# Kernel optimization log

Hardware: AMD Instinct MI355X
Metric: run time of the kernel (lower is better)

Reference implementation:

```python
import jax, jax.numpy as jnp
from jax import lax

D_MODEL = 1024
BATCH = 16
SEQ = 256
DEPTH = 2
DEC_BATCH = 2
DEC_SEQ = 4096
PAST_LEN = 256

GRID_W = 64
N_EVEN = (DEPTH + 1) // 2
N_ODD = DEPTH // 2
EPS = 1e-6
H_A = 4
DH_A = D_MODEL // 8
W_A = H_A * DH_A
CHUNK_A = 128
FORGET_BIAS = 3.0
HQ_B = 8
HKV_B = 2
G_B = HQ_B // HKV_B
DH_B = D_MODEL // 16
W_B = HQ_B * DH_B
QBLOCK = 128
ROPE_THETA = 10000.0
H_C = 16
DH_C = D_MODEL // 16
W_C = H_C * DH_C
WIN_R_MAX = 8
WIN_C = 16
EVEN_SIZES = (W_A, W_A, W_A, W_A, 4 * H_A, W_B, HKV_B * DH_B, HKV_B * DH_B, W_A + W_B)
IN_EVEN = 4 * W_A + 4 * H_A + W_B + 2 * HKV_B * DH_B + W_A + W_B
IN_ODD = 4 * W_C


def offsets(sizes):
    out, acc = [], 0
    for s in sizes[:-1]:
        acc += s
        out.append(acc)
    return out


def rmsnorm(x, g):
    xf = x.astype(jnp.float32)
    y = xf * lax.rsqrt(jnp.mean(xf * xf, axis=-1, keepdims=True) + EPS)
    return (y * g.astype(jnp.float32)).astype(x.dtype)


def modulation(cvec, w, b):
    m = jnp.dot(jax.nn.silu(cvec), w) + b
    return jnp.split(m, 3, axis=-1)


def to_heads(a, n):
    B, T, _ = a.shape
    return a.reshape(B, T, n, -1).transpose(0, 2, 1, 3)


def from_heads(a):
    B, H, T, D = a.shape
    return a.transpose(0, 2, 1, 3).reshape(B, T, H * D)


def axial_rope_tables(n_tok):
    t = jnp.arange(n_tok)
    row = (t // GRID_W).astype(jnp.float32)
    col = (t % GRID_W).astype(jnp.float32)
    quarter = DH_B // 4
    freqs = ROPE_THETA ** (-jnp.arange(quarter, dtype=jnp.float32) / quarter)
    ang_r = row[:, None] * freqs
    ang_c = col[:, None] * freqs
    return (jnp.cos(ang_r), jnp.sin(ang_r), jnp.cos(ang_c), jnp.sin(ang_c))


def rope_half(x, cos, sin):
    x1, x2 = jnp.split(x, 2, axis=-1)
    return jnp.concatenate([x1 * cos - x2 * sin, x1 * sin + x2 * cos], axis=-1)


def axial_rope(x, tables):
    cos_r, sin_r, cos_c, sin_c = (t.astype(x.dtype) for t in tables)
    xr, xc = jnp.split(x, 2, axis=-1)
    return jnp.concatenate([rope_half(xr, cos_r, sin_r), rope_half(xc, cos_c, sin_c)], axis=-1)


def mlstm_scan(q, k, v, ig, fg, C0, n0, m0):
    f32 = jnp.float32
    B, H, T, Dh = q.shape
    L = CHUNK_A
    nc = T // L

    def chunks(a):
        a = a.reshape(B, H, nc, L, *a.shape[3:])
        return jnp.moveaxis(a, 2, 0)

    qc = chunks(q.astype(f32))
    kc = chunks(k.astype(f32) * Dh ** -0.5)
    vc = chunks(v.astype(f32))
    logf = chunks(jax.nn.log_sigmoid(fg.astype(f32)))
    logi = chunks(ig.astype(f32))
    causal = jnp.tril(jnp.ones((L, L), dtype=bool))

    def step(carry, xs):
        C, n, m = carry
        qj, kj, vj, lf, li = xs
        b = jnp.cumsum(lf, axis=-1)
        Dm = jnp.where(causal, b[..., :, None] - b[..., None, :] + li[..., None, :], -jnp.inf)
        m_inter = b + m[..., None]
        m_t = jnp.maximum(m_inter, jnp.max(Dm, axis=-1))
        w_inter = jnp.exp(m_inter - m_t)
        P = jnp.exp(Dm - m_t[..., None]) * jnp.einsum('bhld,bhsd->bhls', qj, kj)
        num = w_inter[..., None] * jnp.einsum('bhvk,bhlk->bhlv', C, qj) + jnp.einsum('bhls,bhsv->bhlv', P, vj)
        den = w_inter * jnp.einsum('bhk,bhlk->bhl', n, qj) + jnp.sum(P, axis=-1)
        h = num / jnp.maximum(jnp.abs(den), jnp.exp(-m_t))[..., None]
        bL = b[..., -1]
        g = bL[..., None] - b + li
        m_new = jnp.maximum(bL + m, jnp.max(g, axis=-1))
        a_st = jnp.exp(bL + m - m_new)
        wk = jnp.exp(g - m_new[..., None])
        C_new = a_st[..., None, None] * C + jnp.einsum('bhs,bhsv,bhsk->bhvk', wk, vj, kj)
        n_new = a_st[..., None] * n + jnp.einsum('bhs,bhsk->bhk', wk, kj)
        return (C_new, n_new, m_new), h

    (C, n, m), hs = lax.scan(step, (C0.astype(f32), n0.astype(f32), m0.astype(f32)), (qc, kc, vc, logf, logi))
    h = jnp.moveaxis(hs, 0, 2).reshape(B, H, T, Dh)
    return h, C, n, m


def block_attend(q, k, v):
    B, KV, G, T, D = q.shape
    nb = T // QBLOCK
    scale = D ** -0.5
    qb = jnp.moveaxis(q.reshape(B, KV, G, nb, QBLOCK, D), 3, 0)

    def blk(qi):
        s = jnp.einsum('bkgqd,bksd->bkgqs', qi, k).astype(jnp.float32) * scale
        p = jax.nn.softmax(s, axis=-1).astype(v.dtype)
        return jnp.einsum('bkgqs,bksd->bkgqd', p, v)

    o = lax.map(blk, qb)
    return jnp.moveaxis(o, 0, 3).reshape(B, KV, G, T, D)


def na_attend(q, k, v, kc, vc, rpb):
    B, H, T, D = q.shape
    rows = T // GRID_W
    wr = min(WIN_R_MAX, rows)
    scale = D ** -0.5
    qg = q.reshape(B, H, rows, GRID_W, D)
    kg = k.reshape(B, H, rows, GRID_W, D)
    vg = v.reshape(B, H, rows, GRID_W, D)
    col = jnp.arange(GRID_W)
    cs = jnp.clip(col - WIN_C // 2, 0, GRID_W - WIN_C)
    col_idx = cs[:, None] + jnp.arange(WIN_C)[None, :]
    rpb_cols = rpb[:, :, col_idx - col[:, None] + WIN_C - 1]

    def row_fn(args):
        r, q_r = args
        rs = jnp.clip(r - wr // 2, 0, rows - wr)
        k_win = lax.dynamic_slice_in_dim(kg, rs, wr, axis=2)[:, :, :, col_idx, :]
        v_win = lax.dynamic_slice_in_dim(vg, rs, wr, axis=2)[:, :, :, col_idx, :]
        bias = rpb_cols[:, rs + jnp.arange(wr) - r + WIN_R_MAX - 1]
        s_loc = (jnp.einsum('bhcd,bhrcwd->bhcrw', q_r, k_win).astype(jnp.float32) * scale
                 + jnp.transpose(bias, (0, 2, 1, 3))[None].astype(jnp.float32))
        s_ctx = jnp.einsum('bhcd,bhpd->bhcp', q_r, kc).astype(jnp.float32) * scale
        p = jax.nn.softmax(jnp.concatenate([s_loc.reshape(B, H, GRID_W, wr * WIN_C), s_ctx], axis=-1), axis=-1)
        p_loc = p[..., :wr * WIN_C].reshape(B, H, GRID_W, wr, WIN_C).astype(v.dtype)
        p_ctx = p[..., wr * WIN_C:].astype(v.dtype)
        return jnp.einsum('bhcrw,bhrcwd->bhcd', p_loc, v_win) + jnp.einsum('bhcp,bhpd->bhcd', p_ctx, vc)

    o = lax.map(row_fn, (jnp.arange(rows), jnp.moveaxis(qg, 2, 0)))
    return jnp.moveaxis(o, 0, 2).reshape(B, H, T, D)


def even_mixer(h, w_in, b_gates, g_hn, g_q, g_k, w_out, st_fwd, st_bwd, kv_ctx, rope):
    B, T, _ = h.shape
    p = jnp.einsum('btd,dn->btn', h, w_in)
    qa, ka, va, oa, gates, qb, kb, vb, z = jnp.split(p, offsets(EVEN_SIZES), axis=-1)
    qa, ka, va, oa = (to_heads(a, H_A) for a in (qa, ka, va, oa))
    g4 = (gates + b_gates).reshape(B, T, 4, H_A).transpose(2, 0, 3, 1)
    ig_f, fg_f, ig_b, fg_b = g4[0], g4[1], g4[2], g4[3]
    rev = lambda a: jnp.flip(a, axis=2)
    h_f, C_f, n_f, m_f = mlstm_scan(qa, ka, va, ig_f, fg_f, *st_fwd)
    h_b, C_b, n_b, m_b = mlstm_scan(rev(qa), rev(ka), rev(va), rev(ig_b), rev(fg_b), *st_bwd)
    ha = rmsnorm(h_f + rev(h_b), g_hn.reshape(H_A, 1, DH_A)) * jax.nn.sigmoid(oa.astype(jnp.float32))
    ha = from_heads(ha.astype(h.dtype))
    qb = rmsnorm(to_heads(qb, HQ_B), g_q)
    kb = rmsnorm(to_heads(kb, HKV_B), g_k)
    vb = to_heads(vb, HKV_B)
    if rope is not None:
        qb = axial_rope(qb, rope)
        kb_pos = axial_rope(kb, rope)
    else:
        kb_pos = kb
    if kv_ctx is None:
        k_all, v_all = kb_pos, vb
    else:
        k_all = jnp.concatenate([kb_pos, kv_ctx[0].astype(kb.dtype)], axis=2)
        v_all = jnp.concatenate([vb, kv_ctx[1].astype(vb.dtype)], axis=2)
    hb = block_attend(qb.reshape(B, HKV_B, G_B, T, DH_B), k_all, v_all).reshape(B, HQ_B, T, DH_B)
    y = jnp.concatenate([ha, from_heads(hb)], axis=-1) * jax.nn.silu(z)
    y = jnp.einsum('btn,nd->btd', y, w_out)
    ctx_tensors = (jnp.stack([C_f, C_b], axis=1), jnp.stack([n_f, n_b], axis=1), jnp.stack([m_f, m_b], axis=1), kb, vb)
    return y, ctx_tensors


def odd_mixer(h, w_in, rpb, w_out, kv_ctx):
    p = jnp.einsum('btd,dn->btn', h, w_in)
    q, k, v, z = jnp.split(p, 4, axis=-1)
    q, k, v = (to_heads(a, H_C) for a in (q, k, v))
    if kv_ctx is None:
        o = block_attend(q[:, :, None], k, v)[:, :, 0]
    else:
        o = na_attend(q, k, v, kv_ctx[0].astype(k.dtype), kv_ctx[1].astype(v.dtype), rpb)
    y = jnp.einsum('btn,nd->btd', from_heads(o) * jax.nn.silu(z), w_out)
    return y, (k, v)


def setup_inputs(seed: int = 0) -> dict:
    key = jax.random.key(seed)
    ks = jax.random.split(key, 32)
    nrm = lambda k, shape, s=1.0: s * jax.random.normal(k, shape, jnp.float32)
    gate_offset = jnp.tile(jnp.repeat(jnp.array([0.0, FORGET_BIAS], jnp.float32), H_A), 2)
    return {
        'x_prompt': nrm(ks[0], (BATCH, SEQ, D_MODEL)),
        'x_sample': nrm(ks[1], (DEC_BATCH, DEC_SEQ, D_MODEL)),
        'state_mlstm_C': nrm(ks[2], (DEC_BATCH, N_EVEN, 2, H_A, DH_A, DH_A), 0.1),
        'state_mlstm_n': nrm(ks[3], (DEC_BATCH, N_EVEN, 2, H_A, DH_A), 0.1),
        'state_mlstm_m': nrm(ks[4], (DEC_BATCH, N_EVEN, 2, H_A)),
        'cache_gqa_k': nrm(ks[5], (DEC_BATCH, N_EVEN, HKV_B, PAST_LEN, DH_B)),
        'cache_gqa_v': nrm(ks[6], (DEC_BATCH, N_EVEN, HKV_B, PAST_LEN, DH_B)),
        'cache_na_k': nrm(ks[7], (DEC_BATCH, N_ODD, H_C, PAST_LEN, DH_C)),
        'cache_na_v': nrm(ks[8], (DEC_BATCH, N_ODD, H_C, PAST_LEN, DH_C)),
        'c': nrm(ks[9], (DEC_BATCH, D_MODEL)),
        'c_ctx': nrm(ks[10], (D_MODEL,)),
        'w_mod': nrm(ks[11], (DEPTH, D_MODEL, 3 * D_MODEL), 0.5 * D_MODEL ** -0.5),
        'b_mod': nrm(ks[12], (DEPTH, 3 * D_MODEL), 0.01),
        'g_pre': 1.0 + nrm(ks[13], (DEPTH, D_MODEL), 0.05),
        'g_post': 1.0 + nrm(ks[14], (DEPTH, D_MODEL), 0.05),
        'w_in_ab': nrm(ks[15], (N_EVEN, D_MODEL, IN_EVEN), D_MODEL ** -0.5),
        'b_gates_ab': gate_offset + nrm(ks[16], (N_EVEN, 4 * H_A), 0.1),
        'g_hnorm_a': 1.0 + nrm(ks[17], (N_EVEN, W_A), 0.05),
        'g_qnorm_b': 1.0 + nrm(ks[18], (N_EVEN, DH_B), 0.05),
        'g_knorm_b': 1.0 + nrm(ks[19], (N_EVEN, DH_B), 0.05),
        'w_out_ab': nrm(ks[20], (N_EVEN, W_A + W_B, D_MODEL), (W_A + W_B) ** -0.5),
        'w_in_c': nrm(ks[21], (N_ODD, D_MODEL, IN_ODD), D_MODEL ** -0.5),
        'rpb_c': nrm(ks[22], (N_ODD, H_C, 2 * WIN_R_MAX - 1, 2 * WIN_C - 1), 0.1),
        'w_out_c': nrm(ks[23], (N_ODD, W_C, D_MODEL), W_C ** -0.5),
    }


def reference(x_prompt, x_sample, state_mlstm_C, state_mlstm_n, state_mlstm_m, cache_gqa_k, cache_gqa_v,
# ... rest of the reference not shown
```

## Files before the change

kernel.hip:

```cpp
#include <hip/hip_runtime.h>
#include <hip/hip_cooperative_groups.h>
#include <cstdio>
#include <cstdint>
namespace cg = cooperative_groups;

#define LAS __attribute__((address_space(3)))
#define DI __device__ __forceinline__
typedef unsigned short bf16_t;
typedef short bf16x8 __attribute__((ext_vector_type(8)));
typedef short s16x4 __attribute__((ext_vector_type(4)));
typedef float f32x4 __attribute__((ext_vector_type(4)));
typedef float f32x2 __attribute__((ext_vector_type(2)));
typedef float f32x16 __attribute__((ext_vector_type(16)));
typedef unsigned u32x4 __attribute__((ext_vector_type(4)));
typedef unsigned u32x2 __attribute__((ext_vector_type(2)));
typedef __bf16 bf16x2_t __attribute__((ext_vector_type(2)));

constexpr int DM = 1024, MP = 4096, MS = 8192, MROWS = 12288, NP = 4096;
constexpr float EPS = 1e-6f;
constexpr float LOG2E = 1.4426950408889634f;
constexpr float QSCALE = 0.125f * LOG2E;
constexpr int C_QA = 0, C_KA = 512, C_VA = 1024, C_OA = 1536, C_G = 2048, C_QB = 2064, C_KB = 2576, C_VB = 2704, C_Z = 2832, C_END = 3856;
constexpr size_t O_YP = 0, O_YS = 4194304, O_C = 12582912, O_N = 14680064, O_M = 14696448, O_GK = 14696576, O_GV = 15220864, O_NK = 15745152, O_NV = 19939456;
constexpr size_t MiB = 1u << 20;
// ... 823 lines not shown
        const f32x4 sc = *(const f32x4*)(SC + ((size_t)qrow * 8 + h * 2 + dir) * 4);
        const float mx = fmaxf(m, sc[2]);
        const float u_t = -mx, w_inter = expf(m - mx), flo = expf(-(sc[1] + mx));
        f32x16 a0, a1;
#pragma unroll
        for (int i = 0; i < 16; ++i) { a0[i] = 0.f; a1[i] = 0.f; }
        const LAS unsigned char* Cp = CL + dir * ML_ARR + (vh * 64 + l32) * ML_PITCH + 16 * half;
#pragma unroll
        for (int s = 0; s < 8; ++s) {
            const bf16x8 A0 = *(const LAS bf16x8*)(Cp + 32 * s);
            const bf16x8 A1 = *(const LAS bf16x8*)(Cp + 32 * ML_PITCH + 32 * s);
            a0 = MFMA32(A0, qf[s], a0); a1 = MFMA32(A1, qf[s], a1);
        }
#pragma unroll
        for (int i = 0; i < 16; ++i) { a0[i] *= w_inter; a1[i] *= w_inter; }
        float dq = 0.f;
#pragma unroll
        for (int s = 0; s < 8; ++s)
#pragma unroll
            for (int e = 0; e < 8; ++e) dq += bf2f((unsigned short)qf[s][e]) * nL[dir * 128 + 16 * s + 8 * half + e];
        dq += __shfl_xor(dq, 32);
        float rsum = 0.f;
        const int st_lo = dir ? wt : 0, st_hi = dir ? 3 : wt;
        for (int st = st_lo; st <= st_hi; ++st) {
            f32x16 S;
#pragma unroll
            for (int i = 0; i < 16; ++i) S[i] = 0.f;
            const LAS unsigned char* Kp = KL + (st * 32 + l32) * ML_PITCH + 16 * half;
#pragma unroll
            for (int s = 0; s < 8; ++s) { const bf16x8 A = *(const LAS bf16x8*)(Kp + 32 * s); S = MFMA32(A, qf[s], S); }
#pragma unroll
            for (int i = 0; i < 16; ++i) {
                const int sl = st * 32 + crow(i, half);
                const bool valid = dir ? (sl >= tl) : (sl <= tl);
                const float dcy = __expf(u_t + aL[dir * 128 + sl]);
                const float p = valid ? S[i] * dcy : 0.f;
                S[i] = p; rsum += p;
            }
            const bf16x8 pf0 = pack8(S[0], S[1], S[2], S[3], S[4], S[5], S[6], S[7]);
            const bf16x8 pf1 = pack8(S[8], S[9], S[10], S[11], S[12], S[13], S[14], S[15]);
            const LAS unsigned char* Vp = VL + (vh * 64 + l32) * ML_PITCH + (st * 32 + 8 * half) * 2;
            {
                const bf16x8 A0 = *(const LAS bf16x8*)(Vp), A1 = *(const LAS bf16x8*)(Vp + 32 * ML_PITCH);
                a0 = MFMA32(A0, pf0, a0); a1 = MFMA32(A1, pf0, a1);
                const bf16x8 B0 = *(const LAS bf16x8*)(Vp + 32), B1 = *(const LAS bf16x8*)(Vp + 32 * ML_PITCH + 32);
                a0 = MFMA32(B0, pf1, a0); a1 = MFMA32(B1, pf1, a1);
            }
        }
        rsum += __shfl_xor(rsum, 32);
        const float den = w_inter * dq + rsum;
        const float inv = 1.f / fmaxf(fabsf(den), flo);
#pragma unroll
        for (int i = 0; i < 16; ++i) { hs0[i] += a0[i] * inv; hs1[i] += a1[i] * inv; }
    }
    float ssq = 0.f;
#pragma unroll
    for (int i = 0; i < 16; ++i) ssq += hs0[i] * hs0[i] + hs1[i] * hs1[i];
    ssq += __shfl_xor(ssq, 32);
    if (half == 0) ssqL[w * 32 + l32] = ssq;
    __syncthreads();
    const float tot = ssq + ssqL[(w ^ 4) * 32 + l32];
    const float rn = rsqrtf(tot * (1.f / 128.f) + EPS);
    {
        LAS float* ht = (LAS float*)lds;
#pragma unroll
        for (int vt = 0; vt < 2; ++vt)
#pragma unroll
            for (int i = 0; i < 16; ++i) ht[tl * 129 + vh * 64 + vt * 32 + crow(i, half)] = (vt == 0 ? hs0[i] : hs1[i]) * rn;
        __syncthreads();
#pragma unroll
        for (int j = 0; j < 4; ++j) {
            const int idx = tid + 512 * j, row = idx >> 4, pc = idx & 15, col = h * 128 + pc * 8;
            const bf16_t* prow = P + (size_t)(R0 + row) * NP;
            const u32x4 oa = *(const u32x4*)(prow + C_OA + col), zz = *(const u32x4*)(prow + C_Z + col);
            const f32x4 g0 = *(const f32x4*)(ghn + col), g1 = *(const f32x4*)(ghn + col + 4);
            const LAS float* sp = ht + row * 129 + pc * 8;
            u32x4 ov;
            ov.x = cvtpk(sp[0] * g0[0] * sigmf(__uint_as_float(oa.x << 16)) * __uint_as_float(zz.x << 16), sp[1] * g0[1] * sigmf(__uint_as_float(oa.x & 0xffff0000u)) * __uint_as_float(zz.x & 0xffff0000u));
            ov.y = cvtpk(sp[2] * g0[2] * sigmf(__uint_as_float(oa.y << 16)) * __uint_as_float(zz.y << 16), sp[3] * g0[3] * sigmf(__uint_as_float(oa.y & 0xffff0000u)) * __uint_as_float(zz.y & 0xffff0000u));
            ov.z = cvtpk(sp[4] * g1[0] * sigmf(__uint_as_float(oa.z << 16)) * __uint_as_float(zz.z << 16), sp[5] * g1[1] * sigmf(__uint_as_float(oa.z & 0xffff0000u)) * __uint_as_float(zz.z & 0xffff0000u));
            ov.w = cvtpk(sp[6] * g1[2] * sigmf(__uint_as_float(oa.w << 16)) * __uint_as_float(zz.w << 16), sp[7] * g1[3] * sigmf(__uint_as_float(oa.w & 0xffff0000u)) * __uint_as_float(zz.w & 0xffff0000u));
            if (usewt) wt16(wtd, Yg + (size_t)(R0 + row) * DM + col, ov); else *(u32x4*)(Yg + (size_t)(R0 + row) * DM + col) = ov;
        }
    }
    if (pcnt) asm volatile("s_waitcnt vmcnt(0)" ::: "memory");
    __syncthreads();
    if (pcnt && tid == 0) __hip_atomic_fetch_add(pcnt + 16 * (R0 >> 8), 1u, __ATOMIC_RELAXED, __HIP_MEMORY_SCOPE_AGENT);
}

DI void transpose_item(const float* W, int K, int N, bf16_t* WT, LAS float* scr, int item, int lane) {
    const int nblk = (N + 31) / 32, kb = item / nblk, nb = item % nblk, k0 = 64 * kb, n0 = 32 * nb;
    const int nn = n0 + (lane & 31);
    float tv[32];
#pragma unroll
    for (int i = 0; i < 32; ++i) { const int kk = 2 * i + (lane >> 5); tv[i] = (nn < N) ? W[(size_t)(k0 + kk) * N + nn] : 0.f; }
#pragma unroll
    for (int i = 0; i < 32; ++i) { const int kk = 2 * i + (lane >> 5); scr[kk * 33 + (lane & 31)] = tv[i]; }
    asm volatile("s_waitcnt lgkmcnt(0)" ::: "memory");
    const int c = lane & 7;
#pragma unroll
    for (int j = 0; j < 4; ++j) { const int n = (lane >> 3) + 8 * j; const LAS float* s = scr + (8 * c) * 33 + n;
        u32x4 o; o.x = cvtpk(s[0 * 33], s[1 * 33]); o.y = cvtpk(s[2 * 33], s[3 * 33]); o.z = cvtpk(s[4 * 33], s[5 * 33]); o.w = cvtpk(s[6 * 33], s[7 * 33]);
        *(u32x4*)(WT + (size_t)(n0 + n) * K + k0 + 8 * c) = o; }
    asm volatile("s_waitcnt lgkmcnt(0)" ::: "memory");
}

template <int NR>
DI void prenorm_rows(const float* const (&xrow)[NR], const float* gpre, const float* const (&md)[NR], bf16_t* const (&orow)[NR], int lane) {
    f32x4 v[NR][4];
#pragma unroll
    for (int r = 0; r < NR; ++r)
#pragma unroll
        for (int j = 0; j < 4; ++j) v[r][j] = *(const f32x4*)(xrow[r] + 4 * lane + 256 * j);
#pragma unroll
    for (int r = 0; r < NR; ++r) {
        float s = 0.f;
#pragma unroll
        for (int j = 0; j < 4; ++j) s += (v[r][j].x * v[r][j].x + v[r][j].y * v[r][j].y) + (v[r][j].z * v[r][j].z + v[r][j].w * v[r][j].w);
        const float rr = rsqrtf(wave_sum(s) * (1.f / DM) + EPS);
#pragma unroll
        for (int j = 0; j < 4; ++j) {
            const int c = 4 * lane + 256 * j;
            const f32x4 g = *(const f32x4*)(gpre + c), a = *(const f32x4*)(md[r] + 1024 + c), b = *(const f32x4*)(md[r] + c);
            f32x4 o;
#pragma unroll
            for (int e = 0; e < 4; ++e) o[e] = v[r][j][e] * rr * g[e] * (1.f + a[e]) + b[e];
            u32x2 w; w.x = cvtpk(o[0], o[1]); w.y = cvtpk(o[2], o[3]);
            *(u32x2*)(orow[r] + c) = w;
        }
    }
}
template <bool NEXT, int NR, bool XBF, bool X1BF>
DI void postnorm_rows(const float* const (&xrow)[NR], const bf16_t* const (&yrow)[NR], const float* gpost, const float* const (&md0)[NR], float* const (&x1row)[NR],
                      const float* gpre, const float* const (&md1)[NR], bf16_t* const (&hrow)[NR], int lane) {
    f32x4 y[NR][4], x[NR][4];
#pragma unroll
    for (int r = 0; r < NR; ++r)
#pragma unroll
        for (int j = 0; j < 4; ++j) {
            const u32x2 raw = *(const u32x2*)(yrow[r] + 4 * lane + 256 * j);
            y[r][j] = (f32x4){__uint_as_float(raw.x << 16), __uint_as_float(raw.x & 0xffff0000u), __uint_as_float(raw.y << 16), __uint_as_float(raw.y & 0xffff0000u)};
            if (XBF) {
                const u32x2 rx = *(const u32x2*)((const bf16_t*)xrow[r] + 4 * lane + 256 * j);
                x[r][j] = (f32x4){__uint_as_float(rx.x << 16), __uint_as_float(rx.x & 0xffff0000u), __uint_as_float(rx.y << 16), __uint_as_float(rx.y & 0xffff0000u)};
            } else x[r][j] = *(const f32x4*)(xrow[r] + 4 * lane + 256 * j);
        }
#pragma unroll
    for (int r = 0; r < NR; ++r) {
        float s = 0.f;
#pragma unroll
        for (int j = 0; j < 4; ++j) s += (y[r][j].x * y[r][j].x + y[r][j].y * y[r][j].y) + (y[r][j].z * y[r][j].z + y[r][j].w * y[r][j].w);
        const float rr = rsqrtf(wave_sum(s) * (1.f / DM) + EPS);
        float s1 = 0.f;
#pragma unroll
        for (int j = 0; j < 4; ++j) {
            const int c = 4 * lane + 256 * j;
            const f32x4 g = *(const f32x4*)(gpost + c), gt = *(const f32x4*)(md0[r] + 2048 + c);
#pragma unroll
            for (int e = 0; e < 4; ++e) x[r][j][e] = x[r][j][e] + gt[e] * (y[r][j][e] * rr * g[e]);
            if (X1BF) { u32x2 wx; wx.x = cvtpk(x[r][j][0], x[r][j][1]); wx.y = cvtpk(x[r][j][2], x[r][j][3]); *(u32x2*)((bf16_t*)x1row[r] + c) = wx; }
            else *(f32x4*)(x1row[r] + c) = x[r][j];
            s1 += (x[r][j].x * x[r][j].x + x[r][j].y * x[r][j].y) + (x[r][j].z * x[r][j].z + x[r][j].w * x[r][j].w);
        }
        if (NEXT) {
            const float r1 = rsqrtf(wave_sum(s1) * (1.f / DM) + EPS);
#pragma unroll
            for (int j = 0; j < 4; ++j) {
                const int c = 4 * lane + 256 * j;
                const f32x4 g = *(const f32x4*)(gpre + c), a = *(const f32x4*)(md1[r] + 1024 + c), b = *(const f32x4*)(md1[r] + c);
                f32x4 o;
#pragma unroll
                for (int e = 0; e < 4; ++e) o[e] = x[r][j][e] * r1 * g[e] * (1.f + a[e]) + b[e];
                u32x2 w; w.x = cvtpk(o[0], o[1]); w.y = cvtpk(o[2], o[3]);
                *(u32x2*)(hrow[r] + c) = w;
            }
        }
    }
}

#define XB_TMO      128
#define XB_XCNT(j)  (256  + 64 * (j))
#define XB_XSUB(j)  (1280 + 64 * (j))
#define XB_XGEN(j)  (2304 + 64 * (j))
#define XB_TOP      3328
#define XB_TOPGEN   3392
#define XCD_BAR_WORDS 3456
#define XB_SPIN_CAP (1u << 18)
DI unsigned xb_ld(unsigned* p)              { return __hip_atomic_load(p, __ATOMIC_RELAXED, __HIP_MEMORY_SCOPE_AGENT); }
DI unsigned xb_add(unsigned* p, unsigned v) { return __hip_atomic_fetch_add(p, v, __ATOMIC_RELAXED, __HIP_MEMORY_SCOPE_AGENT); }
DI unsigned xb_xcc_id() { return (unsigned)__builtin_amdgcn_s_getreg((3 << 11) | 20) & 0xFu; }
#define XB_SPIN(cond, bar) do { unsigned _sp = 0; while (cond) { __builtin_amdgcn_s_sleep(1); \
    if ((++_sp & 255u) == 0u) { if (xb_ld(&(bar)[XB_TMO])) break; if (_sp > XB_SPIN_CAP) { atomicAdd(&(bar)[XB_TMO], 1u); break; } } } } while (0)
struct XcdBarrier { unsigned* bar; unsigned x; volatile LAS unsigned* st; };
DI XcdBarrier xcd_barrier_post(unsigned* bar, volatile LAS unsigned* st) {
    XcdBarrier b; b.bar = bar; b.x = xb_xcc_id(); b.st = st;
    if (threadIdx.x == 0) (void)xb_add(&bar[XB_XCNT(b.x)], 1u);
    return b;
}
DI void xcd_barrier_complete(unsigned* bar, unsigned x, unsigned& nloc, unsigned& nx) {
    const unsigned G = gridDim.x * gridDim.y * gridDim.z;
    unsigned sum, cnt, mine, sp = 0u;
    for (;;) {
        sum = 0u; cnt = 0u; mine = 0u;
#pragma unroll
        for (unsigned j = 0; j < 16; ++j) { const unsigned c = xb_ld(&bar[XB_XCNT(j)]); sum += c; cnt += (c > 0u) ? 1u : 0u; mine = (j == x) ? c : mine; }
        if (sum == G) break;
        __builtin_amdgcn_s_sleep(1);
        if ((++sp & 255u) == 0u) { if (xb_ld(&bar[XB_TMO])) break; if (sp > XB_SPIN_CAP) { atomicAdd(&bar[XB_TMO], 1u); break; } }
    }
    nloc = mine > 0u ? mine : 1u; nx = cnt > 0u ? cnt : 1u;
}
DI void xcd_barrier(const XcdBarrier& b) {
    asm volatile("s_waitcnt vmcnt(0)" ::: "memory");
    __syncthreads();
    if (threadIdx.x == 0) {
        unsigned* bar = b.bar;
        __builtin_amdgcn_s_waitcnt(0);
        unsigned nloc = b.st[0], nx = b.st[1];
        if (nloc == 0u) { xcd_barrier_complete(bar, b.x, nloc, nx); b.st[0] = nloc; b.st[1] = nx; }
        const unsigned old = xb_add(&bar[XB_XSUB(b.x)], 1u);
        const unsigned gen = old / nloc;
        if (old + 1u == (gen + 1u) * nloc) {
            __builtin_amdgcn_fence(__ATOMIC_RELEASE, "agent");
            asm volatile("s_waitcnt vmcnt(0)" ::: "memory");
            const unsigned og = xb_add(&bar[XB_TOP], 1u);
            const unsigned tg = og / nx;
            if (og + 1u == (tg + 1u) * nx) xb_add(&bar[XB_TOPGEN], 1u);
            else XB_SPIN(xb_ld(&bar[XB_TOPGEN]) == tg, bar);
            __builtin_amdgcn_fence(__ATOMIC_ACQUIRE, "agent");
            xb_add(&bar[XB_XGEN(b.x)], 1u);
            asm volatile("s_waitcnt vmcnt(0)" ::: "memory");
        } else {
            XB_SPIN(xb_ld(&bar[XB_XGEN(b.x)]) == gen, bar);
            __builtin_amdgcn_fence(__ATOMIC_ACQUIRE, "agent");
            asm volatile("s_waitcnt vmcnt(0)" ::: "memory");
        }
    }
    __syncthreads();
}

__global__ void __launch_bounds__(512, 2) fwd_megakernel(Params p) {
    extern __shared__ __attribute__((aligned(16))) unsigned char lds_raw[];
    LAS unsigned char* lds = (LAS unsigned char*)lds_raw;
    cg::grid_group grid = cg::this_grid();
    const int tid = threadIdx.x;
    const int G = gridDim.x, blk = blockIdx.x;
#define lane ((int)(threadIdx.x & 63u))
#define wave (__builtin_amdgcn_readfirstlane((int)(threadIdx.x >> 6)))
#define gw (blk * 8 + wave)
    const int NGW = G * 8;
    unsigned char* ws = p.ws;
    float* out = p.out;
    const float* x_prompt = p.in[0]; const float* x_sample = p.in[1];
    const float* st_C = p.in[2]; const float* st_n = p.in[3]; const float* st_m = p.in[4];
    const float* gpre = p.in[13]; const float* gpost = p.in[14];
    float* MOD = (float*)(ws + WS_MOD); float* Gt = (float*)(ws + WS_G); float* SC = (float*)(ws + WS_SC); float* CH = (float*)(ws + WS_CH);
    float* UN = (float*)(ws + WS_UN); float* NST = (float*)(ws + WS_NST); float* MJ = (float*)(ws + WS_MJ);
    bf16_t* CK = (bf16_t*)(ws + WS_CK); bf16_t* CVT = (bf16_t*)(ws + WS_CVT); bf16_t* NK = (bf16_t*)(ws + WS_NK); bf16_t* NVT = (bf16_t*)(ws + WS_NVT);
    bf16_t* WINE = (bf16_t*)(ws + WS_WINE); bf16_t* WOUTE = (bf16_t*)(ws + WS_WOUTE); bf16_t* WINO = (bf16_t*)(ws + WS_WINO); bf16_t* WOUTO = (bf16_t*)(ws + WS_WOUTO);
    bf16_t* H = (bf16_t*)(ws + WS_H); bf16_t* KT = (bf16_t*)(ws + WS_KT); bf16_t* VT = (bf16_t*)(ws + WS_VT); bf16_t* Y2 = (bf16_t*)(ws + WS_Y2);
    bf16_t* P = (bf16_t*)(ws + WS_P); bf16_t* CST = (bf16_t*)(ws + WS_CST); bf16_t* QB = (bf16_t*)(ws + WS_QB); bf16_t* KB = (bf16_t*)(ws + WS_KB);
    bf16_t* VBT = (bf16_t*)(ws + WS_VBT); bf16_t* U = (bf16_t*)(ws + WS_U); bf16_t* VCT = (bf16_t*)(ws + WS_VCT);
    bf16_t* X1P = (bf16_t*)(ws + WS_X1P); bf16_t* X1S = (bf16_t*)(ws + WS_X1S);
#define X1ROW(r) ((r) < MP ? X1P + (size_t)(r) * DM : X1S + (size_t)((r) - MP) * DM)
    const int lo = p.ph_lo, hi = p.ph_hi;
    volatile LAS unsigned* bst = (volatile LAS unsigned*)(lds + LDS_BYTES - 64);
    if (tid == 0) { bst[0] = 0u; bst[1] = 0u; }
    __syncthreads();
    XcdBarrier xbar = xcd_barrier_post((unsigned*)(ws + WS_BAR), bst);
    if (p.coop == 2) grid.sync();
#define IN(k) (lo <= (k) && (k) < hi)
#define SEAM(k) do { if (p.coop && IN(k) && IN((k) + 1)) { for (int sr_ = 0; sr_ < SYNC_REP; ++sr_) xcd_barrier(xbar); } } while (0)
#define REPEAT(k) _Pragma("unroll 1") for (int rep_ = 0; rep_ < 1 + ((REP_MASK >> (k)) & 1); ++rep_)

    if (IN(0)) REPEAT(0) {
        for (int mb = blk; mb < 192; mb += G) {
            const int l = mb / 96, j0 = (mb % 96) * 32;
            LAS float* sL = (LAS float*)lds;
            LAS float* red = sL + 3072;
            for (int i = tid; i < 3072; i += 512) { const int v = i >> 10, k = i & 1023; const float cv = (v == 0) ? p.in[10][k] : p.in[9][(v - 1) * 1024 + k]; sL[i] = siluf(cv); }
            __syncthreads();
            const int col = tid & 31, kg = tid >> 5;
            float a0 = 0.f, a1 = 0.f, a2 = 0.f;
            const float* wp = p.in[11] + ((size_t)l * 1024 + kg * 64) * 3072 + j0 + col;
#pragma unroll
            for (int i0 = 0; i0 < 64; i0 += 32) {
                float wv[32];
#pragma unroll
                for (int i = 0; i < 32; ++i) wv[i] = wp[(size_t)(i0 + i) * 3072];
#pragma unroll
                for (int i = 0; i < 32; ++i) { const int k = kg * 64 + i0 + i; a0 += sL[k] * wv[i]; a1 += sL[1024 + k] * wv[i]; a2 += sL[2048 + k] * wv[i]; }
            }
            red[(0 * 16 + kg) * 32 + col] = a0; red[(1 * 16 + kg) * 32 + col] = a1; red[(2 * 16 + kg) * 32 + col] = a2;
            __syncthreads();
            if (tid < 96) { const int v = tid >> 5, c = tid & 31; float s = p.in[12][l * 3072 + j0 + c];
                for (int k2 = 0; k2 < 16; ++k2) s += red[(v * 16 + k2) * 32 + c];
                __hip_atomic_store(MOD + (l * 3 + v) * 3072 + j0 + c, s, __ATOMIC_RELAXED, __HIP_MEMORY_SCOPE_AGENT); }
            asm volatile("s_waitcnt vmcnt(0)" ::: "memory");
            __syncthreads();
            if (tid == 0) __hip_atomic_fetch_add((unsigned*)(ws + 16384) + 16 * 160, 1u, __ATOMIC_RELAXED, __HIP_MEMORY_SCOPE_AGENT);
        }
        {
            LAS float* scr = (LAS float*)(lds + wave * 16384);
            const int I_E = 16 * 121, I_O = 16 * 32, I_C = 16 * 128;
            const int NIT = I_E + I_O + I_C + I_O;
            for (int it = gw; it < NIT; it += NGW) {
                int r = it;
                if (r < I_E) { transpose_item(p.in[15], 1024, 3856, WINE, scr, r, lane); continue; } r -= I_E;
                if (r < I_O) { transpose_item(p.in[20], 1024, 1024, WOUTE, scr, r, lane); continue; } r -= I_O;
                if (r < I_C) { transpose_item(p.in[21], 1024, 4096, WINO, scr, r, lane); continue; } r -= I_C;
                transpose_item(p.in[23], 1024, 1024, WOUTO, scr, r, lane);
            }
        }
        {
            const int gt = blk * 512 + tid, NT = G * 512;
            for (int i = gt; i < 65536; i += NT) {
                CK[i] = f2bf(p.in[5][i]);
                const int d = i & 63, s = (i >> 6) & 255, bh = i >> 14;
                CVT[(bh * 64 + d) * 256 + s] = f2bf(p.in[6][i]);
            }
            for (int i = gt; i < 524288; i += NT) {
                NK[i] = f2bf(p.in[7][i]);
                const int d = i & 63, s = (i >> 6) & 255, bh = i >> 14;
                NVT[(bh * 64 + d) * 256 + s] = f2bf(p.in[8][i]);
            }
        }
        __syncthreads();
        if (tid == 0) {
            unsigned* c = (unsigned*)(ws + 16384) + 16 * 160; unsigned spins = 0;
            while (__hip_atomic_load(c, __ATOMIC_RELAXED, __HIP_MEMORY_SCOPE_AGENT) < 192u) { __builtin_amdgcn_s_sleep(1); if (++spins > (1u << 22)) break; }
            __builtin_amdgcn_fence(__ATOMIC_ACQUIRE, "agent");
            asm volatile("s_waitcnt vmcnt(0)" ::: "memory");
        }
        __syncthreads();
    }
    if (IN(1)) REPEAT(1) {
        for (int row0 = gw; row0 < MROWS; row0 += 2 * NGW) {
            const float* xr[2]; const float* md[2]; bf16_t* orow[2];
#pragma unroll
            for (int r = 0; r < 2; ++r) {
                const int row = min(row0 + r * NGW, MROWS - 1);
                const int v = row < MP ? 0 : 1 + ((row - MP) >> 12);
                xr[r] = row < MP ? x_prompt + (size_t)row * DM : x_sample + (size_t)(row - MP) * DM;
                md[r] = MOD + (0 * 3 + v) * 3072; orow[r] = H + (size_t)row * DM;
            }
            prenorm_rows<2>(xr, gpre, md, orow, lane);
        }
    }
    SEAM(1);
    if (IN(2)) REPEAT(2) {
        pg8::Gemm g{H, WINE, MROWS, 4096, 1024}; pg8::StaticOrder S; S.init(MROWS, 4096, G, blk);
        EpiEvenIn E{P, KT, VT, VBT, Gt, out};
        pg8::gemm_phase(lds, g, S, E);
    }
    SEAM(2);
    if (IN(3)) REPEAT(3) {
        for (int it = gw; it < 768; it += NGW) {
            int sid, h, dir, js;
            if (it < 256) { js = it & 1; dir = (it >> 1) & 1; h = (it >> 2) & 3; sid = it >> 4; }
            else { const int r = it - 256; js = r & 31; dir = (r >> 5) & 1; h = (r >> 6) & 3; sid = 16 + (r >> 8); }
            gate_scan_item(sid, h, dir, js, lane, Gt, p.in[16], SC, CH);
        }
        for (int row0 = gw; row0 < MROWS; row0 += 2 * NGW) {
            const int row1 = row0 + NGW; const bool two = row1 < MROWS;
            u32x4 ra[2], rb[2];
            ra[0] = *(const u32x4*)(P + (size_t)row0 * NP + C_QB + lane * 8); ra[1] = *(const u32x4*)(P + (size_t)row0 * NP + C_KB + lane * 8);
            if (two) { rb[0] = *(const u32x4*)(P + (size_t)row1 * NP + C_QB + lane * 8); rb[1] = *(const u32x4*)(P + (size_t)row1 * NP + C_KB + lane * 8); }
            qknorm_item(row0, lane, ra, p.in[18], p.in[19], QB, KB, out);
            if (two) qknorm_item(row1, lane, rb, p.in[18], p.in[19], QB, KB, out);
        }
    }
    SEAM(3);
    const bool gate67 = (G >= (MROWS / 256) * (DM / 256)) && p.coop && IN(4) && IN(5) && IN(6) && IN(7);
    unsigned* pcntA = (unsigned*)(ws + 65536);
    const bool gate45 = (G == 256) && p.coop && IN(4) && IN(5) && IN(6);
    unsigned* ucnt = (unsigned*)(ws + 49152);
    if (IN(4)) REPEAT(4) {
        const WT wtw4 = mk_wt(ws, (unsigned)WS_END);
        const int NIT = 256 + 768 + 128;
        for (int it = blk; it < NIT; it += G) {
            if (it < 256) {
                const int xcd = it & 7, jj = it >> 3, b = xcd >> 2, kv = (xcd >> 1) & 1, idx = (xcd & 1) * 32 + jj, qh = kv * 4 + (idx & 3), qblk = idx >> 2;
                const int rowq = MP + b * 4096 + qblk * 256;
                attn_item<0>(lds, tid, QB + (size_t)rowq * 512 + qh * 64, 512,
                             CK + (size_t)((b * 2 + kv) * 256) * 64, 64, CVT + (size_t)((b * 2 + kv) * 64) * 256, 256, 4,
                             KB + (size_t)(MP + b * 4096) * 128 + kv * 64, 128, VBT + (size_t)(kv * 64) * MROWS + MP + b * 4096, MROWS, 64,
                             0, 0, nullptr,
                             P + (size_t)rowq * NP + C_Z + 512 + qh * 64, NP, H + (size_t)rowq * DM + 512 + qh * 64, DM, wtw4, gate67, gate67 ? pcntA + 16 * (rowq >> 8) : nullptr);
            } else if (it < 256 + 768) {
                const int r0 = it - 256; int sid, h, dir, js;
                if (r0 < 256) { js = r0 & 1; dir = (r0 >> 1) & 1; h = (r0 >> 2) & 3; sid = r0 >> 4; }
                else { const int r = r0 - 256; js = r & 31; dir = (r >> 5) & 1; h = (r >> 6) & 3; sid = 16 + (r >> 8); }
                mlstm_u_item(lds, tid, sid, h, dir, js, SC, CH, st_m, KT, VT, U, UN, wtw4, gate45 ? ucnt : nullptr);
            } else {
                const int r = it - 1024, qh = r & 7, b = r >> 3, kv = qh >> 2;
                const int rowq = b * 256;
                attn_item<0>(lds, tid, QB + (size_t)rowq * 512 + qh * 64, 512,
                             KB, 128, VBT, MROWS, 0,
                             KB + (size_t)rowq * 128 + kv * 64, 128, VBT + (size_t)(kv * 64) * MROWS + rowq, MROWS, 4,
                             0, 0, nullptr,
                             P + (size_t)rowq * NP + C_Z + 512 + qh * 64, NP, H + (size_t)rowq * DM + 512 + qh * 64, DM, wtw4, gate67, gate67 ? pcntA + 16 * (rowq >> 8) : nullptr);
            }
        }
    }
    if (!gate45) SEAM(4);
    const bool gate56 = (G == 256) && p.coop && IN(5) && IN(6);
    unsigned* chcnt = (unsigned*)(ws + 32768);
    if (IN(5)) REPEAT(5) {
        const WT wtw = mk_wt(ws, (unsigned)WS_END);
        const int NT = G * 512;
        const int nS = 16 * 2048, nP = 128 * 2048;
        const int perS = (nS + G - 1) / G;
        const int nvb = gate56 ? 2 : 1;
        const int sblk = gate56 ? blk - 128 : blk;
        if (!gate56 || blk >= 128) {
            for (int ps = 0; ps < 2; ++ps) {
                const int pass = 1 - ps;
                if (gate45) {
                    if (tid == 0) {
                        unsigned spins = 0; bool ok = false;
                        while (!ok) {
                            ok = true;
                            for (int vbi = 0; vbi < 2; ++vbi) {
                                const int vb = sblk + 128 * vbi;
                                if (pass == 1) {
                                    ok = ok && __hip_atomic_load(ucnt + 16 * (vb >> 2), __ATOMIC_RELAXED, __HIP_MEMORY_SCOPE_AGENT) >= 2u
                                            && __hip_atomic_load(ucnt + 16 * ((vb >> 2) + 64), __ATOMIC_RELAXED, __HIP_MEMORY_SCOPE_AGENT) >= 2u;
                                    if (vb < 36) for (int q = 0; q < 4; ++q) { const int c = vb * 4 + q; ok = ok && __hip_atomic_load(ucnt + 16 * c, __ATOMIC_RELAXED, __HIP_MEMORY_SCOPE_AGENT) >= (c < 128 ? 2u : 32u); }
                                } else ok = ok && __hip_atomic_load(ucnt + 16 * (128 + (vb >> 4)), __ATOMIC_RELAXED, __HIP_MEMORY_SCOPE_AGENT) >= 32u;
                            }
                            if (!ok) { __builtin_amdgcn_s_sleep(1); if (++spins > (1u << 22)) break; }
                        }
                        __builtin_amdgcn_fence(__ATOMIC_ACQUIRE, "agent");
                        asm volatile("s_waitcnt vmcnt(0)" ::: "memory");
                    }
                    __syncthreads();
                }
                for (int vbi = 0; vbi < nvb; ++vbi) {
                    const int vb = sblk + 128 * vbi;
                    int i0, i1, st;
                    if (pass == 1) { i0 = vb * 512 + tid; i1 = nP; st = NT; }
                    else if (gate56) { const bool on = (vbi == 0) && (tid < 256); i0 = on ? (sblk + 128 * (tid >> 7)) * 128 + (tid & 127) : 0; i1 = on ? i0 + 1 : 0; st = 1; }
                    else { i0 = vb * perS + tid; i1 = min((vb + 1) * perS, nS); st = 512; }
                    for (int idx0 = i0; idx0 < i1; idx0 += st) {
            const int idx = pass == 0 ? nP + idx0 : idx0;
            const int chain = idx >> 11, e8 = (idx & 2047) * 8;
            int sid, h, dir;
            if (chain < 128) { dir = chain & 1; h = (chain >> 1) & 3; sid = chain >> 3; } else { const int r = chain - 128; dir = r & 1; h = (r >> 1) & 3; sid = 16 + (r >> 3); }
            const int nc = sid < 16 ? 2 : 32, base = chain_base(sid, h, dir);
            float cur[8];
            if (sid < 16) {
#pragma unroll
                for (int e = 0; e < 8; ++e) cur[e] = 0.f;
            } else {
                const float* c0 = st_C + ((size_t)(((sid - 16) * 2 + dir) * 4 + h)) * 16384 + e8;
                const f32x4 a = *(const f32x4*)c0, b = *(const f32x4*)(c0 + 4);
                cur[0] = a[0]; cur[1] = a[1]; cur[2] = a[2]; cur[3] = a[3]; cur[4] = b[0]; cur[5] = b[1]; cur[6] = b[2]; cur[7] = b[3];
            }
            float m = chain_m0(st_m, sid, h, dir);
            const bf16_t* __restrict__ Ub = U + (size_t)base * 16384 + e8;
            bf16_t* __restrict__ Cb = CST + (size_t)base * 16384 + e8;
            for (int js0 = 0; js0 < nc; js0 += 8) {
                u32x4 raw[8];
#pragma unroll
                for (int j = 0; j < 8; ++j) if (js0 + j < nc) raw[j] = *(const u32x4*)(Ub + (size_t)(js0 + j) * 16384);
#pragma unroll
                for (int j = 0; j < 8; ++j) if (js0 + j < nc) {
                    const int js = js0 + j;
                    const float bL = CH[(base + js) * 2], rmL = CH[(base + js) * 2 + 1];
                    const float Mx = fmaxf(m, rmL), a = expf(m - Mx), f = expf(rmL - Mx);
                    if (e8 == 0) __hip_atomic_store(MJ + base + js, m, __ATOMIC_RELAXED, __HIP_MEMORY_SCOPE_AGENT);
                    u32x4 wv; wv.x = cvtpk(cur[0], cur[1]); wv.y = cvtpk(cur[2], cur[3]); wv.z = cvtpk(cur[4], cur[5]); wv.w = cvtpk(cur[6], cur[7]);
                    wt16(wtw, Cb + (size_t)js * 16384, wv);
                    cur[0] = a * cur[0] + f * __uint_as_float(raw[j].x << 16); cur[1] = a * cur[1] + f * __uint_as_float(raw[j].x & 0xffff0000u);
                    cur[2] = a * cur[2] + f * __uint_as_float(raw[j].y << 16); cur[3] = a * cur[3] + f * __uint_as_float(raw[j].y & 0xffff0000u);
                    cur[4] = a * cur[4] + f * __uint_as_float(raw[j].z << 16); cur[5] = a * cur[5] + f * __uint_as_float(raw[j].z & 0xffff0000u);
                    cur[6] = a * cur[6] + f * __uint_as_float(raw[j].w << 16); cur[7] = a * cur[7] + f * __uint_as_float(raw[j].w & 0xffff0000u);
                    m = bL + Mx;
                }
            }
            if (sid < 16) {
                float* o = out + O_C + ((size_t)((sid * 2 + dir) * 4 + h)) * 16384 + e8;
                *(f32x4*)o = (f32x4){cur[0], cur[1], cur[2], cur[3]}; *(f32x4*)(o + 4) = (f32x4){cur[4], cur[5], cur[6], cur[7]};
            }
                            }
                }
                if (pass == 1) {
                    for (int vbi = 0; vbi < nvb; ++vbi)
                    for (int idx = (sblk + 128 * vbi) * 512 + tid; idx < 144 * 128; idx += NT) {
            const int chain = idx >> 7, k = idx & 127;
            int sid, h, dir;
            if (chain < 128) { dir = chain & 1; h = (chain >> 1) & 3; sid = chain >> 3; } else { const int r = chain - 128; dir = r & 1; h = (r >> 1) & 3; sid = 16 + (r >> 3); }
            const int nc = sid < 16 ? 2 : 32, base = chain_base(sid, h, dir);
            float cur = sid < 16 ? 0.f : st_n[(((sid - 16) * 2 + dir) * 4 + h) * 128 + k];
            float m = chain_m0(st_m, sid, h, dir);
            for (int js0 = 0; js0 < nc; js0 += 8) {
                float un[8];
#pragma unroll
                for (int j = 0; j < 8; ++j) if (js0 + j < nc) un[j] = UN[(size_t)(base + js0 + j) * 128 + k];
#pragma unroll
                for (int j = 0; j < 8; ++j) if (js0 + j < nc) {
                    const int js = js0 + j;
                    const float bL = CH[(base + js) * 2], rmL = CH[(base + js) * 2 + 1];
                    const float Mx = fmaxf(m, rmL), a = expf(m - Mx), f = expf(rmL - Mx);
                    __hip_atomic_store(NST + (size_t)(base + js) * 128 + k, cur, __ATOMIC_RELAXED, __HIP_MEMORY_SCOPE_AGENT);
                    cur = a * cur + f * un[j];
                    m = bL + Mx;
                }
            }
            if (sid < 16) {
                out[O_N + ((size_t)((sid * 2 + dir) * 4 + h)) * 128 + k] = cur;
                if (k == 0) out[O_M + (sid * 2 + dir) * 4 + h] = m;
            }
                            }
                }
                if (gate56) {
                    asm volatile("s_waitcnt vmcnt(0)" ::: "memory");
                    __syncthreads();
                    if (tid == 0) {
                        for (int vbi = 0; vbi < 2; ++vbi) {
                            const int vb = sblk + 128 * vbi;
                            if (pass == 1) {
                                __hip_atomic_fetch_add(chcnt + 16 * (vb >> 2), 1u, __ATOMIC_RELAXED, __HIP_MEMORY_SCOPE_AGENT);
                                __hip_atomic_fetch_add(chcnt + 16 * ((vb >> 2) + 64), 1u, __ATOMIC_RELAXED, __HIP_MEMORY_SCOPE_AGENT);
                                if (vb < 36) for (int q = 0; q < 4; ++q) __hip_atomic_fetch_add(chcnt + 16 * (vb * 4 + q), 1u, __ATOMIC_RELAXED, __HIP_MEMORY_SCOPE_AGENT);
                            } else {
                                __hip_atomic_fetch_add(chcnt + 16 * (128 + (vb >> 4)), 1u, __ATOMIC_RELAXED, __HIP_MEMORY_SCOPE_AGENT);
                            }
                        }
                    }
                }
            }
        } else {
            const int r = blk, jt = r & 1, h = (r >> 1) & 3, sid = r >> 3;
            if (tid == 0) {
                const int c0 = (sid * 4 + h) * 2; unsigned spins = 0;
                while (__hip_atomic_load(chcnt + 16 * c0, __ATOMIC_RELAXED, __HIP_MEMORY_SCOPE_AGENT) < 5u ||
                       __hip_atomic_load(chcnt + 16 * (c0 + 1), __ATOMIC_RELAXED, __HIP_MEMORY_SCOPE_AGENT) < 5u) { __builtin_amdgcn_s_sleep(1); if (++spins > (1u << 22)) break; }
                __builtin_amdgcn_fence(__ATOMIC_ACQUIRE, "agent");
                asm volatile("s_waitcnt vmcnt(0)" ::: "memory");
            }
            __syncthreads();
            mlstm_out_item(lds, tid, sid, h, jt, SC, MJ, NST, CST, P, VT, p.in[17], H, wtw, gate67, gate67 ? pcntA : nullptr);
        }
    }
    if (!gate56) SEAM(5);
    if (IN(6)) REPEAT(6) {
        const WT wtw = mk_wt(ws, (unsigned)WS_END);
        for (int it = blk; it < (gate56 ? 256 : 384); it += G) {
            int sid, h, jt;
            if (it < 256) { jt = it & 31; h = (it >> 5) & 3; sid = 16 + (it >> 7); }
            else { const int r = it - 256; jt = r & 1; h = (r >> 1) & 3; sid = r >> 3; }
            if (gate56) {
                if (tid == 0) {
                    const int c0 = 128 + ((sid - 16) * 4 + h) * 2; unsigned spins = 0;
                    while (__hip_atomic_load(chcnt + 16 * c0, __ATOMIC_RELAXED, __HIP_MEMORY_SCOPE_AGENT) < 17u ||
                           __hip_atomic_load(chcnt + 16 * (c0 + 1), __ATOMIC_RELAXED, __HIP_MEMORY_SCOPE_AGENT) < 17u) { __builtin_amdgcn_s_sleep(1); if (++spins > (1u << 22)) break; }
                    __builtin_amdgcn_fence(__ATOMIC_ACQUIRE, "agent");
                    asm volatile("s_waitcnt vmcnt(0)" ::: "memory");
                }
                __syncthreads();
            }
            mlstm_out_item(lds, tid, sid, h, jt, SC, MJ, NST, CST, P, VT, p.in[17], H, wtw, gate67, gate67 ? pcntA : nullptr);
        }
    }
    if (!gate67) SEAM(6);
    const bool fuse_mid = (G >= (MROWS / 256) * (DM / 256));
    if (IN(7)) REPEAT(7) {
        pg8::Gemm g{H, WOUTE, MROWS, 1024, 1024}; pg8::StaticOrder S; S.init(MROWS, 1024, G, blk);
        if (fuse_mid) {
            if (gate67) {
                pg8::Unit u0;
                if (S.next(0, u0)) {
                    if (tid == 0) {
                        unsigned spins = 0;
                        while (__hip_atomic_load(pcntA + 16 * u0.pm, __ATOMIC_RELAXED, __HIP_MEMORY_SCOPE_AGENT) < 16u) { __builtin_amdgcn_s_sleep(1); if (++spins > (1u << 22)) break; }
                        __builtin_amdgcn_fence(__ATOMIC_ACQUIRE, "agent");
                        asm volatile("s_waitcnt vmcnt(0)" ::: "memory");
                    }
                }
                __syncthreads();
            }
            EpiMid E{x_prompt, x_sample, MOD, gpost, gpre + DM, X1P, X1S, H, (float*)(ws + WS_G), (unsigned*)(ws + 16384)};
            pg8::gemm_phase(lds, g, S, E);
        } else {
            EpiPlain E{Y2, DM};
            pg8::gemm_phase(lds, g, S, E);
        }
    }
    SEAM(7);
    if (!fuse_mid) {
    if (IN(8)) REPEAT(8) {
        for (int row0 = gw; row0 < MROWS; row0 += 2 * NGW) {
            const float* xr[2]; const bf16_t* yr[2]; const float* md0[2]; const float* md1[2]; float* x1r[2]; bf16_t* hr[2];
#pragma unroll
            for (int r = 0; r < 2; ++r) {
                const int row = min(row0 + r * NGW, MROWS - 1);
                const int v = row < MP ? 0 : 1 + ((row - MP) >> 12);
                xr[r] = row < MP ? x_prompt + (size_t)row * DM : x_sample + (size_t)(row - MP) * DM;
                yr[r] = Y2 + (size_t)row * DM; md0[r] = MOD + (0 * 3 + v) * 3072; md1[r] = MOD + (1 * 3 + v) * 3072;
                x1r[r] = (float*)X1ROW(row); hr[r] = H + (size_t)row * DM;
            }
            postnorm_rows<true, 2, false, true>(xr, yr, gpost, md0, x1r, gpre + DM, md1, hr, lane);
        }
    }
    SEAM(8);
    }
    if (IN(9)) REPEAT(9) {
        pg8::Gemm g{H, WINO, MROWS, 4096, 1024}; pg8::StaticOrder S; S.init(MROWS, 4096, G, blk);
        EpiOddIn E{P, VCT, out};
        pg8::gemm_phase(lds, g, S, E);
    }
    SEAM(9);
    const bool gate1011 = (G >= (MROWS / 256) * (DM / 256)) && p.coop && IN(10) && IN(11);
    unsigned* pcntB = (unsigned*)(ws + 62464);
    if (IN(10)) REPEAT(10) {
        const WT wtw10 = mk_wt(ws, (unsigned)WS_END);
        LAS float* rpbL = (LAS float*)(lds + 8 * AT_TILE);
        for (int it = blk; it < 512 + 256; it += G) {
            if (it < 512) {
                const int xcd = it & 7, jj = (it >> 3) & 31, b = it >> 8, h = 2 * xcd + (jj >> 4), rblk = jj & 15;
                for (int i = tid; i < 640; i += 512) { const int j = i - 64; rpbL[i] = (j >= 0 && j < 465) ? p.in[22][h * 465 + j] * LOG2E : 0.f; }
                const int r0 = rblk * 4;
                const int rs_lo = min(max(r0 - 4, 0), 56), rs_hi = min(max(r0 + 3 - 4, 0), 56) + 7;
                const int rowq = MP + b * 4096 + r0 * 64, rowk = MP + b * 4096 + rs_lo * 64;
                attn_item<1>(lds, tid, P + (size_t)rowq * NP + h * 64, NP,
                             NK + (size_t)((b * 16 + h) * 256) * 64, 64, NVT + (size_t)((b * 16 + h) * 64) * 256, 256, 4,
                             P + (size_t)rowk * NP + 1024 + h * 64, NP, VCT + (size_t)(h * 64) * MROWS + rowk, MROWS, rs_hi - rs_lo + 1,
                             r0, rs_lo, rpbL,
                             P + (size_t)rowq * NP + 3072 + h * 64, NP, H + (size_t)rowq * DM + h * 64, DM, wtw10, gate1011, gate1011 ? pcntB + 16 * (rowq >> 8) : nullptr);
            } else {
                const int r = it - 512, h = r & 15, b = r >> 4;
                const int rowq = b * 256;
                attn_item<0>(lds, tid, P + (size_t)rowq * NP + h * 64, NP,
                             P, NP, VCT, MROWS, 0,
                             P + (size_t)rowq * NP + 1024 + h * 64, NP, VCT + (size_t)(h * 64) * MROWS + rowq, MROWS, 4,
                             0, 0, nullptr,
                             P + (size_t)rowq * NP + 3072 + h * 64, NP, H + (size_t)rowq * DM + h * 64, DM, wtw10, gate1011, gate1011 ? pcntB + 16 * (rowq >> 8) : nullptr);
            }
        }
    }
    if (!gate1011) SEAM(10);
    const bool fuse_last = (G >= (MROWS / 256) * (DM / 256));
    if (IN(11)) REPEAT(11) {
        pg8::Gemm g{H, WOUTO, MROWS, 1024, 1024}; pg8::StaticOrder S; S.init(MROWS, 1024, G, blk);
        if (fuse_last) {
            if (gate1011) {
                pg8::Unit u0;
                if (S.next(0, u0)) {
                    if (tid == 0) {
                        unsigned spins = 0;
                        while (__hip_atomic_load(pcntB + 16 * u0.pm, __ATOMIC_RELAXED, __HIP_MEMORY_SCOPE_AGENT) < 16u) { __builtin_amdgcn_s_sleep(1); if (++spins > (1u << 22)) break; }
                        __builtin_amdgcn_fence(__ATOMIC_ACQUIRE, "agent");
                        asm volatile("s_waitcnt vmcnt(0)" ::: "memory");
                    }
                }
                __syncthreads();
            }
            EpiFinal E{X1P, X1S, MOD, gpost + DM, out, (float*)(ws + WS_G), (unsigned*)(ws + 16384)};
            pg8::gemm_phase(lds, g, S, E);
        } else {
            EpiPlain E{Y2, DM};
            pg8::gemm_phase(lds, g, S, E);
        }
    }
    if (!fuse_last) {
    SEAM(11);
    if (IN(12)) {
        for (int row0 = gw; row0 < MROWS; row0 += 2 * NGW) {
            const float* xr[2]; const bf16_t* yr[2]; const float* md1[2]; float* x1r[2]; bf16_t* hr[2];
#pragma unroll
            for (int r = 0; r < 2; ++r) {
                const int row = min(row0 + r * NGW, MROWS - 1);
                const int v = row < MP ? 0 : 1 + ((row - MP) >> 12);
                xr[r] = (const float*)X1ROW(row); yr[r] = Y2 + (size_t)row * DM; md1[r] = MOD + (1 * 3 + v) * 3072; x1r[r] = out + (size_t)row * DM; hr[r] = nullptr;
            }
            postnorm_rows<false, 2, true, false>(xr, yr, gpost + DM, md1, x1r, nullptr, md1, hr, lane);
        }
    }
    }
#undef IN
#undef SEAM
#undef REPEAT
#undef lane
#undef wave
#undef gw
#undef X1ROW
}

#ifndef MK_COOP
#define MK_COOP 1
#endif
extern "C" void kernel_launch(void* const* d_in, const int* in_sizes, int n_in, void* d_out, int out_size, void* d_ws, size_t ws_size, hipStream_t stream) {
    static int grid = 0;
    if (grid == 0) {
        int dev = 0, cus = 0, per_cu = 0;
        (void)hipGetDevice(&dev);
        (void)hipDeviceGetAttribute(&cus, hipDeviceAttributeMultiprocessorCount, dev);
        (void)hipFuncSetAttribute((const void*)fwd_megakernel, hipFuncAttributeMaxDynamicSharedMemorySize, LDS_BYTES);
        (void)hipOccupancyMaxActiveBlocksPerMultiprocessor(&per_cu, (const void*)fwd_megakernel, 512, LDS_BYTES);
        if (per_cu < 1) { fprintf(stderr, "kernel_launch: occupancy query returned %d\n", per_cu); per_cu = 1; }
        grid = cus * per_cu;
        if (ws_size < WS_END) fprintf(stderr, "kernel_launch: workspace too small (%zu < %zu)\n", ws_size, (size_t)WS_END);
    }
    Params p{};
    for (int i = 0; i < 24; ++i) p.in[i] = (const float*)d_in[i];
    p.out = (float*)d_out; p.ws = (unsigned char*)d_ws;
#if MK_COOP
    p.ph_lo = 0; p.ph_hi = 13; p.coop = 1; p.pad = 0;
    void* args[] = {&p};
    (void)hipMemsetAsync((char*)d_ws + WS_BAR, 0, 131072, stream);
    hipError_t e = hipLaunchCooperativeKernel((const void*)fwd_megakernel, dim3(grid), dim3(512), args, LDS_BYTES, stream);
    if (e != hipSuccess) fprintf(stderr, "cooperative launch failed: %s (grid %d)\n", hipGetErrorString(e), grid);
#else
    for (int ph = 0; ph < 13; ++ph) {
        p.ph_lo = ph; p.ph_hi = ph + 1; p.coop = 0; p.pad = 0;
        hipLaunchKernelGGL(fwd_megakernel, dim3(grid), dim3(512), LDS_BYTES, stream, p);
    }
#endif
}
```

Measured before the change: 667.6 us.

## Defer odd-layer weight transposes and NA cache conversion into idle blocks of GEMM phase

Moves the odd-layer input/output weight transposes and the neighbourhood-attention K/V cache bf16 conversion out of the setup phase and into phase 7. There they run on blocks left idle by the GEMM tile count, or on all blocks after the GEMM when none are idle. The goal is to shorten the serial setup phase and hide this preprocessing behind GEMM work. The conversion loop also batches four loads before storing, to improve memory-level parallelism. The risk is that the converted data must be ready before the odd-layer consumers run, and those consumers rely on the later seam barrier for that.

After: 660.5 us. About the same (-1.1%).

```diff
diff --git a/kernel.hip b/kernel.hip
--- a/kernel.hip
+++ b/kernel.hip
@@ -1149,14 +1149,10 @@
         }
         {
             LAS float* scr = (LAS float*)(lds + wave * 16384);
-            const int I_E = 16 * 121, I_O = 16 * 32, I_C = 16 * 128;
-            const int NIT = I_E + I_O + I_C + I_O;
-            for (int it = gw; it < NIT; it += NGW) {
-                int r = it;
-                if (r < I_E) { transpose_item(p.in[15], 1024, 3856, WINE, scr, r, lane); continue; } r -= I_E;
-                if (r < I_O) { transpose_item(p.in[20], 1024, 1024, WOUTE, scr, r, lane); continue; } r -= I_O;
-                if (r < I_C) { transpose_item(p.in[21], 1024, 4096, WINO, scr, r, lane); continue; } r -= I_C;
-                transpose_item(p.in[23], 1024, 1024, WOUTO, scr, r, lane);
+            const int I_E = 16 * 121, I_O = 16 * 32;
+            for (int it = gw; it < I_E + I_O; it += NGW) {
+                if (it < I_E) transpose_item(p.in[15], 1024, 3856, WINE, scr, it, lane);
+                else transpose_item(p.in[20], 1024, 1024, WOUTE, scr, it - I_E, lane);
             }
         }
         {
@@ -1165,11 +1161,6 @@
                 CK[i] = f2bf(p.in[5][i]);
                 const int d = i & 63, s = (i >> 6) & 255, bh = i >> 14;
                 CVT[(bh * 64 + d) * 256 + s] = f2bf(p.in[6][i]);
-            }
-            for (int i = gt; i < 524288; i += NT) {
-                NK[i] = f2bf(p.in[7][i]);
-                const int d = i & 63, s = (i >> 6) & 255, bh = i >> 14;
-                NVT[(bh * 64 + d) * 256 + s] = f2bf(p.in[8][i]);
             }
         }
         __syncthreads();
@@ -1434,6 +1425,30 @@
             EpiPlain E{Y2, DM};
             pg8::gemm_phase(lds, g, S, E);
         }
+        {
+            const int nunits = (MROWS / 256) * (DM / 256);
+            const bool some_idle = G > nunits;
+            if (!some_idle || blk >= nunits) {
+                const int nw = some_idle ? G - nunits : G, ib = some_idle ? blk - nunits : blk;
+                LAS float* scr = (LAS float*)(lds + wave * 16384);
+                const int I_C = 16 * 128, I_O = 16 * 32;
+                for (int it = ib * 8 + wave; it < I_C + I_O; it += nw * 8) {
+                    if (it < I_C) transpose_item(p.in[21], 1024, 4096, WINO, scr, it, lane);
+                    else transpose_item(p.in[23], 1024, 1024, WOUTO, scr, it - I_C, lane);
+                }
+                const int NT = nw * 512;
+                for (int i0 = ib * 512 + tid; i0 < 524288; i0 += 4 * NT) {
+                    float ka[4], va[4];
+#pragma unroll
+                    for (int k = 0; k < 4; ++k) { const int i = i0 + k * NT; if (i < 524288) { ka[k] = p.in[7][i]; va[k] = p.in[8][i]; } }
+#pragma unroll
+                    for (int k = 0; k < 4; ++k) { const int i = i0 + k * NT; if (i < 524288) {
+                        NK[i] = f2bf(ka[k]);
+                        const int d = i & 63, s2 = (i >> 6) & 255, bh = i >> 14;
+                        NVT[(bh * 64 + d) * 256 + s2] = f2bf(va[k]); } }
+                }
+            }
+        }
     }
     SEAM(7);
     if (!fuse_mid) {
```
